# Performance work log

Measured on AMD Instinct MI355X. Metric: run time of the kernel, lower is better.

The kernel has to match this reference:

```python
"""Two-layer hybrid decoder trunk with sandwich RMSNorm.

Layer 0 (even): one combined input projection feeds two parallel head groups,
  A = chunked gated DeltaNet (short causal conv on q/k/v, per-head decay, delta rule)
  B = S5-style complex-diagonal SSM (groups of 16 channels -> 64 complex states, ZOH,
      associative scan, Re(C x) + D u, GELU + half-GLU).
  Each group output is multiplied by its own SiLU gate path; outputs are concatenated
  and sent through one output projection.
Layer 1 (odd): short gated convolution mixer C, y = B * conv3(C * h), SiLU gate path,
  output projection.
Every sub-layer: x <- x + RMSNorm_post(mixer(RMSNorm_pre(x))).
Input x: (BATCH, SEQ, D_MODEL) float32. Output: (BATCH, SEQ, D_MODEL).
"""
import math
import jax
import jax.numpy as jnp
from jax import lax
import numpy as np

D_MODEL = 1024
BATCH = 2
SEQ = 8192
DEPTH = 2

N_EVEN = (DEPTH + 1) // 2
N_ODD = DEPTH // 2
RMS_EPS = 1e-6

GDN_HEADS = 8
GDN_DK = 128
GDN_DV = 128
GDN_CONV = 4
GDN_CHUNK = 64
GDN_QK = GDN_HEADS * GDN_DK
GDN_V = GDN_HEADS * GDN_DV

S5_WIDTH = D_MODEL
S5_GROUP = 16
S5_GROUPS = S5_WIDTH // S5_GROUP
S5_STATE = 64
S5_MIN_NEG = 1e-4

EVEN_SIZES = (2 * GDN_QK + GDN_V, GDN_V, GDN_HEADS, GDN_HEADS, S5_WIDTH, S5_WIDTH)
EVEN_PROJ = sum(EVEN_SIZES)
EVEN_MIX = GDN_V + S5_WIDTH

SC_WIDTH = 2 * D_MODEL
SC_CONV = 3


def rms_norm(x, w):
    xf = x.astype(jnp.float32)
    xf = xf * lax.rsqrt(jnp.mean(xf * xf, axis=-1, keepdims=True) + RMS_EPS)
    return (xf * w.astype(jnp.float32)).astype(x.dtype)


def l2_normalize(x):
    return x * lax.rsqrt(jnp.sum(x * x, axis=-1, keepdims=True) + RMS_EPS)


def causal_dwconv(x, w):
    k, c = w.shape
    return lax.conv_general_dilated(
        x, w[:, None, :], window_strides=(1,), padding=[(k - 1, 0)],
        dimension_numbers=("NWC", "WIO", "NWC"), feature_group_count=c)


def split_cols(t, sizes):
    idx = [int(i) for i in np.cumsum(sizes)[:-1]]
    return jnp.split(t, idx, axis=-1)


def gated_delta_rule_chunked(q, k, v, beta, g):
    """q,k: (B,S,H,Dk)  v: (B,S,H,Dv)  beta,g: (B,S,H) float32; g is log-decay (<=0).
    S_t = exp(g_t) S_{t-1} (I - beta_t k_t k_t^T) + beta_t k_t v_t^T,  o_t = S_t^T q_t."""
    bsz, s, h, dk = q.shape
    dv = v.shape[-1]
    c = GDN_CHUNK
    n = s // c

    def to_chunks(t):
        t = t.reshape((bsz, n, c, h) + t.shape[3:])
        return jnp.moveaxis(t, 3, 1)

    q, k, v, beta, g = (to_chunks(t) for t in (q, k, v, beta, g))
    gc = jnp.cumsum(g, axis=-1)
    causal = jnp.tril(jnp.ones((c, c), dtype=bool))
    strict = jnp.tril(jnp.ones((c, c), dtype=bool), -1)
    decay = jnp.exp(jnp.where(causal, gc[..., :, None] - gc[..., None, :], -jnp.inf))
    kb = k * beta[..., None]
    lower = jnp.where(strict, jnp.einsum("bhncd,bhnmd->bhncm", kb, k) * decay, 0.0)
    eye = jnp.eye(c, dtype=jnp.float32)
    rhs = jnp.concatenate([v * beta[..., None], kb * jnp.exp(gc)[..., None]], axis=-1)
    sol = lax.linalg.triangular_solve(lower + eye, rhs, left_side=True, lower=True,
                                      unit_diagonal=True)
    u_c, w_c = sol[..., :dv], sol[..., dv:]
    attn = jnp.einsum("bhncd,bhnmd->bhncm", q, k) * decay
    q_dec = q * jnp.exp(gc)[..., None]
    k_dec = k * jnp.exp(gc[..., -1:] - gc)[..., None]
    g_last = jnp.exp(gc[..., -1])

    def step(state, xs):
        q_n, a_n, u_n, w_n, k_n, gl_n = xs
        v_new = u_n - jnp.einsum("bhcd,bhde->bhce", w_n, state)
        o_n = (jnp.einsum("bhcd,bhde->bhce", q_n, state)
               + jnp.einsum("bhcm,bhme->bhce", a_n, v_new))
        state = state * gl_n[..., None, None] + jnp.einsum("bhcd,bhce->bhde", k_n, v_new)
        return state, o_n

    xs = tuple(jnp.moveaxis(t, 2, 0) for t in (q_dec, attn, u_c, w_c, k_dec, g_last))
    state0 = jnp.zeros((bsz, h, dk, dv), jnp.float32)
    _, o = lax.scan(step, state0, xs)
    return o.transpose(1, 0, 3, 2, 4).reshape(bsz, s, h, dv)


def _complex_affine_combine(e1, e2):
    a1r, a1i, b1r, b1i = e1
    a2r, a2i, b2r, b2i = e2
    return (a2r * a1r - a2i * a1i,
            a2r * a1i + a2i * a1r,
            a2r * b1r - a2i * b1i + b2r,
            a2r * b1i + a2i * b1r + b2i)


def s5_ssm(u, lam_re, lam_im, b_re, b_im, c_re, c_im, log_dt, d):
    """u: (B,S,W). Per group g: x_t = Abar x_{t-1} + Bbar u_t (complex, 64 states),
    y_t = Re(C x_t) + D u_t."""
    bsz, s, _ = u.shape
    f32 = jnp.float32
    uf = u.astype(f32).reshape(bsz, s, S5_GROUPS, S5_GROUP)
    lr = jnp.minimum(lam_re.astype(f32), -S5_MIN_NEG)
    li = lam_im.astype(f32)
    dt = jnp.exp(log_dt.astype(f32))[:, None]
    mag = jnp.exp(lr * dt)
    ab_re = mag * jnp.cos(li * dt)
    ab_im = mag * jnp.sin(li * dt)
    den = lr * lr + li * li
    nr, ni = ab_re - 1.0, ab_im
    f_re = (nr * lr + ni * li) / den
    f_im = (ni * lr - nr * li) / den
    br, bi = b_re.astype(f32), b_im.astype(f32)
    bb_re = f_re[..., None] * br - f_im[..., None] * bi
    bb_im = f_re[..., None] * bi + f_im[..., None] * br
    bu_re = jnp.einsum("bsgh,gph->bsgp", uf, bb_re)
    bu_im = jnp.einsum("bsgh,gph->bsgp", uf, bb_im)
    a_re = jnp.broadcast_to(ab_re, (1, s, S5_GROUPS, S5_STATE))
    a_im = jnp.broadcast_to(ab_im, (1, s, S5_GROUPS, S5_STATE))
    _, _, x_re, x_im = lax.associative_scan(
        _complex_affine_combine, (a_re, a_im, bu_re, bu_im), axis=1)
    y = (jnp.einsum("bsgp,ghp->bsgh", x_re, c_re.astype(f32))
         - jnp.einsum("bsgp,ghp->bsgh", x_im, c_im.astype(f32)))
    y = y.reshape(bsz, s, S5_WIDTH) + d.astype(f32) * u.astype(f32)
    return y.astype(u.dtype)


def even_mixer(h, w_in, conv_w, a_log, dt_bias, gdn_norm_w, lam_re, lam_im,
               b_re, b_im, c_re, c_im, log_dt, s5_d, w_glu, w_out):
    bsz, s, _ = h.shape
    f32 = jnp.float32
    proj = h @ w_in
    qkv, z_a, b_raw, a_raw, u, z_b = split_cols(proj, EVEN_SIZES)
    qkv = jax.nn.silu(causal_dwconv(qkv, conv_w))
    q, k, v = split_cols(qkv, (GDN_QK, GDN_QK, GDN_V))
    q = l2_normalize(q.astype(f32).reshape(bsz, s, GDN_HEADS, GDN_DK)) * (GDN_DK ** -0.5)
    k = l2_normalize(k.astype(f32).reshape(bsz, s, GDN_HEADS, GDN_DK))
    v = v.astype(f32).reshape(bsz, s, GDN_HEADS, GDN_DV)
    beta = jax.nn.sigmoid(b_raw.astype(f32))
    g = -jnp.exp(a_log.astype(f32)) * jax.nn.softplus(a_raw.astype(f32) + dt_bias.astype(f32))
    o = gated_delta_rule_chunked(q, k, v, beta, g)
    o = rms_norm(o, gdn_norm_w).reshape(bsz, s, GDN_V).astype(h.dtype)
    y_a = o * jax.nn.silu(z_a)
    y = jax.nn.gelu(s5_ssm(u, lam_re, lam_im, b_re, b_im, c_re, c_im, log_dt, s5_d))
    y = y * jax.nn.sigmoid(y @ w_glu)
    y_b = y * jax.nn.silu(z_b)
    return jnp.concatenate([y_a, y_b], axis=-1) @ w_out


def odd_mixer(h, w_in, conv_w, w_out):
    gb, gc, hv, z = split_cols(h @ w_in, (SC_WIDTH, SC_WIDTH, SC_WIDTH, SC_WIDTH))
    y = gb * causal_dwconv(gc * hv, conv_w)
    return (y * jax.nn.silu(z)) @ w_out


def setup_inputs(seed: int = 0) -> dict:
    key = jax.random.key(seed)
    ks = jax.random.split(key, 24)
    f32 = jnp.float32
    nrm = lambda k, shp, sc: jax.random.normal(k, shp, f32) * sc
    log_lo, log_hi = math.log(1e-3), math.log(1e-1)
    dt0 = jnp.exp(jax.random.uniform(ks[5], (N_EVEN, GDN_HEADS), f32, log_lo, log_hi))
    lam_im0 = jnp.pi * jnp.arange(S5_STATE, dtype=f32)
    return {
        "x": nrm(ks[0], (BATCH, SEQ, D_MODEL), 1.0),
        "norm_pre": 1.0 + nrm(ks[1], (DEPTH, D_MODEL), 0.02),
        "norm_post": 1.0 + nrm(ks[2], (DEPTH, D_MODEL), 0.02),
        "w_in_even": nrm(ks[3], (N_EVEN, D_MODEL, EVEN_PROJ), D_MODEL ** -0.5),
        "conv_qkv": nrm(ks[4], (N_EVEN, GDN_CONV, 2 * GDN_QK + GDN_V), GDN_CONV ** -0.5),
        "a_log": jnp.log(jax.random.uniform(ks[6], (N_EVEN, GDN_HEADS), f32, 1.0, 16.0)),
        "dt_bias": dt0 + jnp.log(-jnp.expm1(-dt0)),
        "gdn_norm_w": 1.0 + nrm(ks[7], (N_EVEN, GDN_DV), 0.02),
        "s5_lam_re": -0.5 + nrm(ks[8], (N_EVEN, S5_GROUPS, S5_STATE), 1e-3),
        "s5_lam_im": lam_im0 + nrm(ks[9], (N_EVEN, S5_GROUPS, S5_STATE), 1e-3),
        "s5_b_re": nrm(ks[10], (N_EVEN, S5_GROUPS, S5_STATE, S5_GROUP), (2 * S5_GROUP) ** -0.5),
        "s5_b_im": nrm(ks[11], (N_EVEN, S5_GROUPS, S5_STATE, S5_GROUP), (2 * S5_GROUP) ** -0.5),
        "s5_c_re": nrm(ks[12], (N_EVEN, S5_GROUPS, S5_GROUP, S5_STATE), S5_STATE ** -0.5),
        "s5_c_im": nrm(ks[13], (N_EVEN, S5_GROUPS, S5_GROUP, S5_STATE), S5_STATE ** -0.5),
        "s5_log_dt": jax.random.uniform(ks[14], (N_EVEN, S5_GROUPS), f32, log_lo, log_hi),
        "s5_d": nrm(ks[15], (N_EVEN, S5_WIDTH), 1.0),
        "w_glu": nrm(ks[16], (N_EVEN, S5_WIDTH, S5_WIDTH), S5_WIDTH ** -0.5),
        "w_out_even": nrm(ks[17], (N_EVEN, EVEN_MIX, D_MODEL), EVEN_MIX ** -0.5),
        "w_in_odd": nrm(ks[18], (N_ODD, D_MODEL, 4 * SC_WIDTH), D_MODEL ** -0.5),
        "conv_short": nrm(ks[19], (N_ODD, SC_CONV, SC_WIDTH), SC_CONV ** -0.5),
        "w_out_odd": nrm(ks[20], (N_ODD, SC_WIDTH, D_MODEL), SC_WIDTH ** -0.5),
    }


def reference(x, norm_pre, norm_post, w_in_even, conv_qkv, a_log, dt_bias, gdn_norm_w,
              s5_lam_re, s5_lam_im, s5_b_re, s5_b_im, s5_c_re, s5_c_im, s5_log_dt, s5_d,
              w_glu, w_out_even, w_in_odd, conv_short, w_out_odd):
    for layer in range(DEPTH):
        i = layer // 2
        h = rms_norm(x, norm_pre[layer])
        if layer % 2 == 0:
            y = even_mixer(h, w_in_even[i], conv_qkv[i], a_log[i], dt_bias[i], gdn_norm_w[i],
                           s5_lam_re[i], s5_lam_im[i], s5_b_re[i], s5_b_im[i],
                           s5_c_re[i], s5_c_im[i], s5_log_dt[i], s5_d[i],
                           w_glu[i], w_out_even[i])
        else:
            y = odd_mixer(h, w_in_odd[i], conv_short[i], w_out_odd[i])
        x = x + rms_norm(y, norm_post[layer]).astype(x.dtype)
    return x
```

## Files before the change

### kernel.hip

```cpp
#include <hip/hip_runtime.h>
#include <hip/hip_cooperative_groups.h>
#include <cstdio>
namespace cg = cooperative_groups;

#define LAS __attribute__((address_space(3)))
typedef unsigned short bf16_t;
typedef short bf16x8 __attribute__((ext_vector_type(8)));
typedef float f32x4 __attribute__((ext_vector_type(4)));
typedef float f32x16 __attribute__((ext_vector_type(16)));
typedef unsigned u32x4 __attribute__((ext_vector_type(4)));
typedef unsigned u32x2 __attribute__((ext_vector_type(2)));

constexpr int TOK = 16384, DM = 1024, SEQ = 8192;
constexpr int NP1 = 6400;
constexpr int NIT = 2048;

constexpr size_t OFF_WT1 = 0;
constexpr size_t OFF_WTG = OFF_WT1 + (size_t)NP1 * 1024 * 2;
constexpr size_t OFF_WTO0 = OFF_WTG + (size_t)1024 * 1024 * 2;
constexpr size_t OFF_WT2 = OFF_WTO0 + (size_t)1024 * 2048 * 2;
constexpr size_t OFF_WTO1 = OFF_WT2 + (size_t)8192 * 1024 * 2;
constexpr size_t OFF_H = OFF_WTO1 + (size_t)1024 * 2048 * 2;
constexpr size_t OFF_QKV = OFF_H + (size_t)TOK * 1024 * 2;
constexpr size_t OFF_UU = OFF_QKV + (size_t)TOK * 3072 * 2;
// ... 450 lines not shown
                }
#pragma unroll
                for (int j = 0; j < 4; ++j) {
                    float v = y[j] + C.dco * bf2f(ucuro[mt * 4 + j]);
                    const float inner = 0.7978845608028654f * (v + 0.044715f * v * v * v);
                    v = v / (1.0f + __expf(-2.0f * inner));
                    UU[(t0 + 16 * mt + 4 * fq + j) * 1024 + 16 * g + fr] = f2bf(v);
                }
            }
            asm volatile("s_waitcnt lgkmcnt(0)" ::: "memory");
            __builtin_amdgcn_wave_barrier();
        }
    }
}

__device__ __forceinline__ void phase_s5(const Prm& p, unsigned char* lds, int bg) {
    const int b = bg >> 6, g = bg & 63;
    const int tid = threadIdx.x, wv = tid >> 6, lane = tid & 63, n = lane & 31, hh = lane >> 5, fr = lane & 15, fq = lane >> 4;
    bf16_t* sX = (bf16_t*)(lds + wv * 8704);
    float* sXE = (float*)(lds + 8 * 8704);
    bf16_t* UU = (bf16_t*)(p.ws + OFF_UU);
    const float* lam_re = p.in[8]; const float* lam_im = p.in[9]; const float* b_re = p.in[10]; const float* b_im = p.in[11];
    const float* c_re = p.in[12]; const float* c_im = p.in[13];
    S5C C;
    const double dt = exp_d((double)p.in[14][g]);
    float fre[2], fim[2];
#pragma unroll
    for (int tp = 0; tp < 2; ++tp) {
        const int pp = n + 32 * tp;
        const double lr = (double)fminf(lam_re[g * 64 + pp], -1e-4f), li = (double)lam_im[g * 64 + pp];
#pragma unroll
        for (int k = 0; k < 4; ++k) { double sn, cs; sincos_d(li * dt * (k + 1), sn, cs); const double mag = exp_d(lr * dt * (k + 1)); C.ar[tp][k] = (float)(mag * cs); C.ai[tp][k] = (float)(mag * sn); }
        { double sn, cs; sincos_d(li * dt * 512.0, sn, cs); const double mag = exp_d(lr * dt * 512.0); C.a512r[tp] = (float)(mag * cs); C.a512i[tp] = (float)(mag * sn); }
        double sn, cs; sincos_d(li * dt, sn, cs);
        const double mag = exp_d(lr * dt), abr = mag * cs, abi = mag * sn;
        const double den = lr * lr + li * li, nr = abr - 1.0, ni = abi;
        fre[tp] = (float)((nr * lr + ni * li) / den); fim[tp] = (float)((ni * lr - nr * li) / den);
    }
#pragma unroll
    for (int tl = 0; tl < 4; ++tl) {
        const int tp = tl >> 1, ri = tl & 1, pp = n + 32 * tp;
#pragma unroll
        for (int j = 0; j < 8; ++j) {
            const int ch = 8 * hh + j;
            const float br = b_re[(g * 64 + pp) * 16 + ch], bi = b_im[(g * 64 + pp) * 16 + ch];
            const float v = ri == 0 ? fre[tp] * br - fim[tp] * bi : fre[tp] * bi + fim[tp] * br;
            C.BB[tl][j] = (short)f2bf(v);
        }
    }
#pragma unroll
    for (int ks = 0; ks < 4; ++ks)
#pragma unroll
        for (int j = 0; j < 8; ++j) {
            const int k = 32 * ks + 8 * fq + j, pp = k >> 1, ri = k & 1;
            const float v = ri == 0 ? c_re[(g * 16 + fr) * 64 + pp] : -c_im[(g * 16 + fr) * 64 + pp];
            C.CC[ks][j] = (short)f2bf(v);
        }
    C.dco = p.in[15][16 * g + fr];
    for (int rd = 0; rd < 2; ++rd) {
        const int chunk = wv + 8 * rd;
        float st[2][2] = {{0.f, 0.f}, {0.f, 0.f}};
        s5_chunk<false>(C, UU, b, g, chunk, st, sX, lane);
        if (hh == 0) {
#pragma unroll
            for (int tp = 0; tp < 2; ++tp) { sXE[(chunk * 64 + n + 32 * tp) * 2 + 0] = st[tp][0]; sXE[(chunk * 64 + n + 32 * tp) * 2 + 1] = st[tp][1]; }
        }
    }
    __syncthreads();
    for (int rd = 0; rd < 2; ++rd) {
        const int chunk = wv + 8 * rd;
        float st[2][2] = {{0.f, 0.f}, {0.f, 0.f}};
        for (int c2 = 0; c2 < chunk; ++c2) {
#pragma unroll
            for (int tp = 0; tp < 2; ++tp) {
                const float er = sXE[(c2 * 64 + n + 32 * tp) * 2 + 0], ei = sXE[(c2 * 64 + n + 32 * tp) * 2 + 1];
                const float nr = C.a512r[tp] * st[tp][0] - C.a512i[tp] * st[tp][1] + er, ni = C.a512r[tp] * st[tp][1] + C.a512i[tp] * st[tp][0] + ei;
                st[tp][0] = nr; st[tp][1] = ni;
            }
        }
        s5_chunk<true>(C, UU, b, g, chunk, st, sX, lane);
    }
    __syncthreads();
}

__device__ __forceinline__ void phase_gdn_prep(const Prm& p, unsigned char* lds, int it0, int nrounds) {
    const int tid0 = threadIdx.x, hb = tid0 >> 8;
    unsigned char* base = lds + hb * 76800;
    bf16_t* sQ = (bf16_t*)base;
    bf16_t* sK = (bf16_t*)(base + 17408);
    bf16_t* sV = (bf16_t*)(base + 2 * 17408);
    float* sL = (float*)(base + 3 * 17408);
    float* sBeta = (float*)(base + 4 * 17408);
    float* sGc = sBeta + 64; float* sEg = sGc + 64; float* sBE = sEg + 64;
    float* sCW = sBE + 64;
    bf16_t* QKV = (bf16_t*)(p.ws + OFF_QKV); const bf16_t* HALO = (const bf16_t*)(p.ws + OFF_HALO);
    const float* BA = (const float*)(p.ws + OFF_BA); float* GL = (float*)(p.ws + OFF_GL);
    bf16_t* WB = (bf16_t*)(p.ws + OFF_WB); bf16_t* ATT = (bf16_t*)(p.ws + OFF_ATT);
    const float* convw = p.in[4];
    for (int rd = 0; rd < nrounds; ++rd) {
        int tid = tid0; asm volatile("" : "+v"(tid));
        const int ht = tid & 255, hw = (tid >> 6) & 3, lane = tid & 63, fr = lane & 15, fq = lane >> 4;
        const int it = it0 + rd * 2 + hb;
        const int b = it >> 10, h = (it >> 7) & 7, nc = it & 127;
        const size_t tokb = (size_t)b * SEQ + (size_t)nc * 64;
#pragma unroll
        for (int i = 0; i < 6; ++i) { const int idx = ht + 256 * i, s3 = idx >> 9, tap = (idx >> 7) & 3, ch = idx & 127; sCW[idx] = convw[tap * 3072 + s3 * 1024 + h * 128 + ch]; }
        __syncthreads();
        {
            const int t0 = (ht >> 4) * 4, cgp = ht & 15;
#pragma unroll 1
            for (int s = 0; s < 3; ++s) {
                const int col = s * 1024 + h * 128 + cgp * 8;
                u32x4 xr[7];
#pragma unroll
                for (int i = 0; i < 7; ++i) {
                    const int tt = t0 - 3 + i;
                    xr[i] = (u32x4){0u, 0u, 0u, 0u};
                    if (tt >= 0) xr[i] = *(const u32x4*)(QKV + (tokb + tt) * 3072 + col);
                    else if (nc > 0) xr[i] = *(const u32x4*)(HALO + ((size_t)(b * 128 + nc - 1) * 3 + (3 + tt)) * 3072 + col);
                }
                f32x4 w0[4], w1[4];
#pragma unroll
                for (int j = 0; j < 4; ++j) { w0[j] = *(const f32x4*)(sCW + s * 512 + j * 128 + cgp * 8); w1[j] = *(const f32x4*)(sCW + s * 512 + j * 128 + cgp * 8 + 4); }
                float o[4][8], ss[4];
#pragma unroll
                for (int tk = 0; tk < 4; ++tk) {
                    float a[8];
#pragma unroll
                    for (int e = 0; e < 8; ++e) a[e] = 0.f;
#pragma unroll
                    for (int j = 0; j < 4; ++j) {
                        const u32x4 xv = xr[tk + j];
                        a[0] += w0[j][0] * lo2f(xv.x); a[1] += w0[j][1] * hi2f(xv.x); a[2] += w0[j][2] * lo2f(xv.y); a[3] += w0[j][3] * hi2f(xv.y);
                        a[4] += w1[j][0] * lo2f(xv.z); a[5] += w1[j][1] * hi2f(xv.z); a[6] += w1[j][2] * lo2f(xv.w); a[7] += w1[j][3] * hi2f(xv.w);
                    }
                    float acc2 = 0.f;
#pragma unroll
                    for (int e = 0; e < 8; ++e) { const float v = siluf_(a[e]); o[tk][e] = v; acc2 += v * v; }
                    ss[tk] = acc2;
                }
                bf16_t* dst = (s == 0 ? sQ : (s == 1 ? sK : sV)) + t0 * 136 + cgp * 8;
#pragma unroll
                for (int tk = 0; tk < 4; ++tk) {
                    float sc = 1.0f;
                    if (s < 2) { float q = ss[tk]; q += __shfl_xor(q, 1); q += __shfl_xor(q, 2); q += __shfl_xor(q, 4); q += __shfl_xor(q, 8); sc = rsqrtf(q + 1e-6f) * (s == 0 ? 0.08838834764831845f : 1.0f); }
                    u32x4 pk;
                    pk.x = pk2(o[tk][0] * sc, o[tk][1] * sc); pk.y = pk2(o[tk][2] * sc, o[tk][3] * sc); pk.z = pk2(o[tk][4] * sc, o[tk][5] * sc); pk.w = pk2(o[tk][6] * sc, o[tk][7] * sc);
                    *(u32x4*)(dst + tk * 136) = pk;
                }
            }
        }
        if (hw == 0) {
            const size_t tg = tokb + lane;
            const float braw = BA[tg * 16 + h], araw = BA[tg * 16 + 8 + h];
            const float beta = 1.0f / (1.0f + expf(-braw));
            const float xx = araw + p.in[6][h];
            const float sp = xx > 20.f ? xx : log1pf(expf(xx));
            float gg = -expf(p.in[5][h]) * sp;
#pragma unroll
            for (int off = 1; off < 64; off <<= 1) { const float o = __shfl_up(gg, off); if (lane >= off) gg += o; }
            sBeta[lane] = beta; sGc[lane] = gg; sEg[lane] = expf(gg); sBE[lane] = beta * expf(gg);
            if (lane == 63) GL[it] = expf(gg);
        }
        __syncthreads();
        {
            bf16x8 aK[4], aQ[4];
#pragma unroll
            for (int ks = 0; ks < 4; ++ks) { aK[ks] = *(const bf16x8*)(sK + (16 * hw + fr) * 136 + 32 * ks + 8 * fq); aQ[ks] = *(const bf16x8*)(sQ + (16 * hw + fr) * 136 + 32 * ks + 8 * fq); }
#pragma unroll
            for (int nt = 0; nt < 4; ++nt) {
                f32x4 kk = (f32x4){0.f, 0.f, 0.f, 0.f}, qk = (f32x4){0.f, 0.f, 0.f, 0.f};
#pragma unroll
                for (int ks = 0; ks < 4; ++ks) {
                    const bf16x8 bK = *(const bf16x8*)(sK + (16 * nt + fr) * 136 + 32 * ks + 8 * fq);
                    kk = __builtin_amdgcn_mfma_f32_16x16x32_bf16(aK[ks], bK, kk, 0, 0, 0);
                    qk = __builtin_amdgcn_mfma_f32_16x16x32_bf16(aQ[ks], bK, qk, 0, 0, 0);
                }
                const int mcol = 16 * nt + fr; const float gm = sGc[mcol];
#pragma unroll
                for (int j = 0; j < 4; ++j) {
                    const int c = 16 * hw + 4 * fq + j;
                    const float dec = __expf(fminf(sGc[c] - gm, 0.f));
                    sL[c * 68 + mcol] = (mcol < c) ? kk[j] * sBeta[c] * dec : 0.f;
                    ATT[(size_t)it * 4096 + c * 64 + mcol] = f2bf((mcol <= c) ? qk[j] * dec : 0.f);
                }
            }
        }
        __syncthreads();
        {
            float x[64];
            const bool isU = ht < 128; const int jc = ht & 127;
            const bf16_t* src = isU ? sV : sK;
            const float* fac = isU ? sBeta : sBE;
#pragma unroll
            for (int cb = 0; cb < 16; ++cb) {
                float a[4];
#pragma unroll
                for (int r = 0; r < 4; ++r) a[r] = bf2f(src[(4 * cb + r) * 136 + jc]) * fac[4 * cb + r];
#pragma unroll
                for (int m4 = 0; m4 < cb; ++m4)
#pragma unroll
                    for (int r = 0; r < 4; ++r) {
                        const f32x4 l = *(const f32x4*)(sL + (4 * cb + r) * 68 + 4 * m4);
                        a[r] -= l[0] * x[4 * m4] + l[1] * x[4 * m4 + 1] + l[2] * x[4 * m4 + 2] + l[3] * x[4 * m4 + 3];
                    }
                const f32x4 d1 = *(const f32x4*)(sL + (4 * cb + 1) * 68 + 4 * cb), d2 = *(const f32x4*)(sL + (4 * cb + 2) * 68 + 4 * cb), d3 = *(const f32x4*)(sL + (4 * cb + 3) * 68 + 4 * cb);
                x[4 * cb] = a[0];
                x[4 * cb + 1] = a[1] - d1[0] * x[4 * cb];
                x[4 * cb + 2] = a[2] - d2[0] * x[4 * cb] - d2[1] * x[4 * cb + 1];
                x[4 * cb + 3] = a[3] - d3[0] * x[4 * cb] - d3[1] * x[4 * cb + 1] - d3[2] * x[4 * cb + 2];
            }
            if (isU) {
                const int w8 = jc >> 4, nn = jc & 15;
#pragma unroll
                for (int rq = 0; rq < 4; ++rq)
#pragma unroll
                    for (int pc = 0; pc < 2; ++pc) {
                        const int c0 = 32 * pc + 8 * rq;
                        u32x4 o; o.x = pk2(x[c0 + 0], x[c0 + 1]); o.y = pk2(x[c0 + 2], x[c0 + 3]); o.z = pk2(x[c0 + 4], x[c0 + 5]); o.w = pk2(x[c0 + 6], x[c0 + 7]);
                        const int L = ((w8 * 2 + pc) * 64 + rq * 16 + nn) * 8;
                        *(u32x4*)(QKV + (tokb + (L >> 7)) * 3072 + 2048 + h * 128 + (L & 127)) = o;
                    }
            }
            __syncthreads();
            if (!isU) {
                bf16_t* sW2 = (bf16_t*)sL;
#pragma unroll
                for (int c = 0; c < 64; ++c) sW2[c * 136 + jc] = f2bf(-x[c]);
            }
        }
        __syncthreads();
        {
            const bf16_t* sW2 = (const bf16_t*)sL;
#pragma unroll
            for (int i = 0; i < 4; ++i) { const int ch = ht + 256 * i, r = ch >> 4, c8 = (ch & 15) * 8; *(u32x4*)(WB + (size_t)it * 8192 + r * 128 + c8) = *(const u32x4*)(sW2 + r * 136 + c8); }
        }
        {
            const int c = ht >> 2, ds = (ht & 3) * 32; const float eg = sEg[c];
#pragma unroll
            for (int c8 = 0; c8 < 4; ++c8) {
                const u32x4 v = *(const u32x4*)(sQ + c * 136 + ds + c8 * 8); u32x4 o;
                o.x = pk2(lo2f(v.x) * eg, hi2f(v.x) * eg); o.y = pk2(lo2f(v.y) * eg, hi2f(v.y) * eg); o.z = pk2(lo2f(v.z) * eg, hi2f(v.z) * eg); o.w = pk2(lo2f(v.w) * eg, hi2f(v.w) * eg);
                *(u32x4*)(QKV + (tokb + c) * 3072 + h * 128 + ds + c8 * 8) = o;
            }
            const int d = ht >> 1, cs = (ht & 1) * 32; const float gl = sGc[63];
#pragma unroll
            for (int c8 = 0; c8 < 4; ++c8) {
                float v[8];
#pragma unroll
                for (int e = 0; e < 8; ++e) { const int cc = cs + c8 * 8 + e; v[e] = bf2f(sK[cc * 136 + d]) * __expf(gl - sGc[cc]); }
                u32x4 o; o.x = pk2(v[0], v[1]); o.y = pk2(v[2], v[3]); o.z = pk2(v[4], v[5]); o.w = pk2(v[6], v[7]);
                *(u32x4*)(QKV + (tokb + (d >> 1)) * 3072 + 1024 + h * 128 + (d & 1) * 64 + cs + c8 * 8) = o;
            }
        }
        __syncthreads();
    }
}

constexpr int SC_WQ = 32768, SC_KA = 24576, SC_KA0 = 3 * SC_WQ;
static_assert(SC_KA0 + 2 * SC_KA <= LDS_BYTES, "scan LDS layout");
__device__ __forceinline__ bf16x8 pack2(const f32x4& a, const f32x4& b) {
    u32x4 r; r.x = pk2(a[0], a[1]); r.y = pk2(a[2], a[3]); r.z = pk2(b[0], b[1]); r.w = pk2(b[2], b[3]); return __builtin_bit_cast(bf16x8, r);
}
#define MF16(a, b, c) __builtin_amdgcn_mfma_f32_16x16x32_bf16(a, b, c, 0, 0, 0)
#define DMA16(src, dst) __builtin_amdgcn_global_load_lds((const unsigned*)(src), (LAS unsigned*)(dst), 16, 0, 0)
__device__ __forceinline__ void phase_gdn_scan(const Prm& p, LAS unsigned char* lds, int blk) {
    const int tid = threadIdx.x, wv = __builtin_amdgcn_readfirstlane(tid >> 6), lane = tid & 63, n = lane & 15, kq = lane >> 4;
    const int bh = blk & 15, jh = blk >> 4, b = bh >> 3, h = bh & 7;
    const bf16_t* QKV = (const bf16_t*)(p.ws + OFF_QKV); const bf16_t* WB = (const bf16_t*)(p.ws + OFF_WB); const bf16_t* ATT = (const bf16_t*)(p.ws + OFF_ATT);
    const float* GL = (const float*)(p.ws + OFF_GL); bf16_t* O = (bf16_t*)(p.ws + OFF_H);
    const int itb = bh * 128;
    const bf16_t* qkv_b = QKV + (size_t)b * SEQ * 3072;
    if (wv >= 4) {
        const int lw = wv - 4;
        __builtin_amdgcn_s_setprio(3);
        unsigned oW[4], oQ[4], oK[4], oA[2];
#pragma unroll
        for (int i = 0; i < 4; ++i) {
            { const int q = lw * 4 + i, row = 4 * q + (lane >> 4), pg = lane & 15, g = pg ^ ((row & 3) | (((row >> 3) & 3) << 2)); oW[i] = (unsigned)(row * 128 + g * 8); oQ[i] = (unsigned)(row * 3072 + h * 128 + g * 8); }
            { const int q = lw * 4 + i, d = 8 * q + (lane >> 3), pg = lane & 7, g = pg ^ ((d & 3) | (((d >> 3) & 1) << 2)); oK[i] = (unsigned)((d >> 1) * 3072 + 1024 + h * 128 + (d & 1) * 64 + g * 8); }
        }
#pragma unroll
        for (int i = 0; i < 2; ++i) { const int q = lw * 2 + i, c = 8 * q + (lane >> 3), pg = lane & 7, g = pg ^ ((c & 3) | (((c >> 3) & 1) << 2)); oA[i] = (unsigned)(c * 64 + g * 8); }
#define ISSUE_WQ(ck, st) do { const bf16_t* wb_ = WB + (size_t)(itb + (ck)) * 8192; const bf16_t* qb_ = qkv_b + (size_t)(ck) * 64 * 3072; LAS unsigned char* d_ = lds + (st) * SC_WQ + lw * 4096; \
        _Pragma("unroll") for (int i = 0; i < 4; ++i) { DMA16(wb_ + oW[i], d_ + i * 1024); DMA16(qb_ + oQ[i], d_ + 16384 + i * 1024); } } while (0)
#define ISSUE_KA(ck, st) do { const bf16_t* qb_ = qkv_b + (size_t)(ck) * 64 * 3072; const bf16_t* ab_ = ATT + (size_t)(itb + (ck)) * 4096; LAS unsigned char* d_ = lds + SC_KA0 + (st) * SC_KA; \
        _Pragma("unroll") for (int i = 0; i < 4; ++i) DMA16(qb_ + oK[i], d_ + (lw * 4 + i) * 1024); \
        _Pragma("unroll") for (int i = 0; i < 2; ++i) DMA16(ab_ + oA[i], d_ + 16384 + (lw * 2 + i) * 1024); } while (0)
        ISSUE_WQ(0, 0); ISSUE_KA(0, 0); ISSUE_WQ(1, 1);
        asm volatile("s_waitcnt vmcnt(0)" ::: "memory"); __builtin_amdgcn_s_barrier(); asm volatile("" ::: "memory");
        int s3 = 2;
        for (int nc = 0; nc < 128; ++nc) {
            const int c1 = nc + 1 < 128 ? nc + 1 : 127, c2 = nc + 2 < 128 ? nc + 2 : 127;
            ISSUE_KA(c1, (nc + 1) & 1);
            ISSUE_WQ(c2, s3);
            s3 = s3 == 2 ? 0 : s3 + 1;
            asm volatile("s_waitcnt vmcnt(8)" ::: "memory");
            __builtin_amdgcn_s_barrier(); asm volatile("" ::: "memory");
        }
        asm volatile("s_waitcnt vmcnt(0)" ::: "memory");
        __builtin_amdgcn_s_setprio(0);
#undef ISSUE_WQ
#undef ISSUE_KA
    } else {
        const float gl0 = GL[itb + lane], gl1 = GL[itb + 64 + lane];
        f32x4 S[8];
#pragma unroll
        for (int dt = 0; dt < 8; ++dt) S[dt] = (f32x4){0.f, 0.f, 0.f, 0.f};
        const int e = 64 * jh + 16 * wv + n;
        unsigned uo[2];
#pragma unroll
        for (int pc = 0; pc < 2; ++pc) { const int L = (((4 * jh + wv) * 2 + pc) * 64 + lane) * 8; uo[pc] = (unsigned)((L >> 7) * 3072 + 2048 + h * 128 + (L & 127)); }
        u32x4 ua[2], ub[2];
#pragma unroll
        for (int pc = 0; pc < 2; ++pc) { ua[pc] = *(const u32x4*)(qkv_b + uo[pc]); ub[pc] = *(const u32x4*)(qkv_b + (size_t)64 * 3072 + uo[pc]); }
        const int rowb = 8 * (n >> 2) + (n & 3), swk = (n & 3) | (((n >> 2) & 1) << 2);
        unsigned offW[4], offK[2];
#pragma unroll
        for (int ks = 0; ks < 4; ++ks) offW[ks] = (unsigned)(rowb * 256 + (((4 * ks + kq) ^ n) << 4));
#pragma unroll
        for (int k2 = 0; k2 < 2; ++k2) offK[k2] = (unsigned)(rowb * 128 + (((4 * k2 + kq) ^ swk) << 4));
        asm volatile("s_waitcnt lgkmcnt(0)" ::: "memory"); __builtin_amdgcn_s_barrier(); asm volatile("" ::: "memory");
        int s3 = 0;
        for (int nc = 0; nc < 128; ++nc) {
            const LAS unsigned char* sWQ = lds + s3 * SC_WQ; const LAS unsigned char* sKA = lds + SC_KA0 + (nc & 1) * SC_KA;
            s3 = s3 == 2 ? 0 : s3 + 1;
            const float gl = __builtin_bit_cast(float, __builtin_amdgcn_readlane(__builtin_bit_cast(int, nc < 64 ? gl0 : gl1), nc & 63));
            f32x4 V[4], Oa[4];
#pragma unroll
            for (int pc = 0; pc < 2; ++pc) {
                const u32x4 uu = ua[pc];
                V[2 * pc] = (f32x4){lo2f(uu.x), hi2f(uu.x), lo2f(uu.y), hi2f(uu.y)}; V[2 * pc + 1] = (f32x4){lo2f(uu.z), hi2f(uu.z), lo2f(uu.w), hi2f(uu.w)};
                ua[pc] = ub[pc];
            }
            { const int c2 = nc + 2 < 128 ? nc + 2 : 127; const bf16_t* ubase = qkv_b + (size_t)c2 * 64 * 3072;
#pragma unroll
              for (int pc = 0; pc < 2; ++pc) ub[pc] = *(const u32x4*)(ubase + uo[pc]); }
#pragma unroll
            for (int ct = 0; ct < 4; ++ct) Oa[ct] = (f32x4){0.f, 0.f, 0.f, 0.f};
            bf16x8 fa[2][8];
#define TOFF(t, pitch) ((32 * ((t) >> 1) + 4 * ((t) & 1)) * (pitch))
#define LD_WQ(dst, ks_) do { _Pragma("unroll") for (int mt = 0; mt < 4; ++mt) { dst[mt] = *(const LAS bf16x8*)(sWQ + offW[ks_] + TOFF(mt, 256)); dst[4 + mt] = *(const LAS bf16x8*)(sWQ + 16384 + offW[ks_] + TOFF(mt, 256)); } } while (0)
            LD_WQ(fa[0], 0);
#pragma unroll
            for (int ks = 0; ks < 4; ++ks) {
                if (ks < 3) LD_WQ(fa[(ks + 1) & 1], ks + 1);
                const bf16x8 sb8 = pack2(S[2 * ks], S[2 * ks + 1]);
                __builtin_amdgcn_sched_barrier(0);
#pragma unroll
                for (int mt = 0; mt < 4; ++mt) { V[mt] = MF16(fa[ks & 1][mt], sb8, V[mt]); Oa[mt] = MF16(fa[ks & 1][4 + mt], sb8, Oa[mt]); }
                __builtin_amdgcn_sched_barrier(0);
            }
#undef LD_WQ
            bf16x8 fb[2][12];
#define LD_AK(dst, k2_) do { _Pragma("unroll") for (int mt = 0; mt < 4; ++mt) dst[mt] = *(const LAS bf16x8*)(sKA + 16384 + offK[k2_] + TOFF(mt, 128)); \
                             _Pragma("unroll") for (int dt = 0; dt < 8; ++dt) dst[4 + dt] = *(const LAS bf16x8*)(sKA + offK[k2_] + TOFF(dt, 128)); } while (0)
            LD_AK(fb[0], 0);
            bf16x8 Vb[2];
            Vb[0] = pack2(V[0], V[1]); Vb[1] = pack2(V[2], V[3]);
#pragma unroll
            for (int dt = 0; dt < 8; ++dt) S[dt] *= gl;
#pragma unroll
            for (int k2 = 0; k2 < 2; ++k2) {
                if (k2 < 1) LD_AK(fb[1], 1);
                __builtin_amdgcn_sched_barrier(0);
#pragma unroll
                for (int mt = 0; mt < 4; ++mt) Oa[mt] = MF16(fb[k2][mt], Vb[k2], Oa[mt]);
#pragma unroll
                for (int dt = 0; dt < 8; ++dt) S[dt] = MF16(fb[k2][4 + dt], Vb[k2], S[dt]);
                __builtin_amdgcn_sched_barrier(0);
            }
#undef LD_AK
#undef TOFF
            bf16_t* obase = O + (size_t)(itb + nc) * 8192 + e * 64 + 8 * kq;
#pragma unroll
            for (int pc = 0; pc < 2; ++pc) *(u32x4*)(obase + 32 * pc) = pack8(Oa[2 * pc], Oa[2 * pc + 1]);
            asm volatile("s_waitcnt lgkmcnt(0)" ::: "memory"); __builtin_amdgcn_s_barrier(); asm volatile("" ::: "memory");
        }
    }
    __syncthreads();
}

__device__ __forceinline__ void phase_ya(const Prm& p, unsigned char* lds) {
    const bf16_t* OT = (const bf16_t*)(p.ws + OFF_H); bf16_t* SZA = (bf16_t*)p.out;
    const float* gw = p.in[7];
    bf16_t* sT = (bf16_t*)lds;
    float* sPart = (float*)(lds + 16384);
    const int tid = threadIdx.x, w = tid >> 6, c = tid & 63;
    for (int it = blockIdx.x; it < NIT; it += gridDim.x) {
        const int b = it >> 10, h = (it >> 7) & 7, nc = it & 127;
        const size_t tok = (size_t)b * SEQ + (size_t)nc * 64 + c;
#pragma unroll
        for (int i = 0; i < 2; ++i) { const int ch = tid + 512 * i; *(u32x4*)(sT + ch * 8) = *(const u32x4*)(OT + (size_t)it * 8192 + ch * 8); }
        const u32x4 z0 = *(const u32x4*)(SZA + tok * 1024 + h * 128 + 16 * w), z1 = *(const u32x4*)(SZA + tok * 1024 + h * 128 + 16 * w + 8);
        __syncthreads();
        float o[16]; float ss = 0.f;
#pragma unroll
        for (int j = 0; j < 16; ++j) { o[j] = bf2f(sT[(16 * w + j) * 64 + c]); ss += o[j] * o[j]; }
        sPart[w * 64 + c] = ss;
        __syncthreads();
        float tot = 0.f;
#pragma unroll
        for (int k = 0; k < 8; ++k) tot += sPart[k * 64 + c];
        const float rstd = rsqrtf(tot * (1.0f / 128.0f) + 1e-6f);
        const unsigned zz[8] = {z0.x, z0.y, z0.z, z0.w, z1.x, z1.y, z1.z, z1.w};
        unsigned r[8];
#pragma unroll
        for (int j = 0; j < 8; ++j)
            r[j] = pk2(o[2 * j] * rstd * gw[16 * w + 2 * j] * lo2f(zz[j]), o[2 * j + 1] * rstd * gw[16 * w + 2 * j + 1] * hi2f(zz[j]));
        *(u32x4*)(SZA + tok * 1024 + h * 128 + 16 * w) = (u32x4){r[0], r[1], r[2], r[3]};
        *(u32x4*)(SZA + tok * 1024 + h * 128 + 16 * w + 8) = (u32x4){r[4], r[5], r[6], r[7]};
        __syncthreads();
    }
}
__device__ __forceinline__ void phase_conv3(const Prm& p) {
    const bf16_t* P = (const bf16_t*)(p.ws + OFF_P); bf16_t* Q = (bf16_t*)(p.ws + OFF_Q); const float* cw = p.in[19];
    const int nth = gridDim.x * 512;
    for (int idx = blockIdx.x * 512 + threadIdx.x; idx < TOK * 256; idx += nth) {
        const int t = idx >> 8, c8 = (idx & 255) * 8, ts = t & (SEQ - 1);
        const u32x4 z4 = (u32x4){0u, 0u, 0u, 0u};
        const u32x4 p0 = *(const u32x4*)(P + (size_t)t * 2048 + c8);
        const u32x4 p1 = ts >= 1 ? *(const u32x4*)(P + (size_t)(t - 1) * 2048 + c8) : z4;
        const u32x4 p2 = ts >= 2 ? *(const u32x4*)(P + (size_t)(t - 2) * 2048 + c8) : z4;
        const u32x4 q = *(const u32x4*)(Q + (size_t)t * 2048 + c8);
        float r[8];
        const unsigned pa[4] = {p0.x, p0.y, p0.z, p0.w}, pb[4] = {p1.x, p1.y, p1.z, p1.w}, pc[4] = {p2.x, p2.y, p2.z, p2.w}, qa[4] = {q.x, q.y, q.z, q.w};
#pragma unroll
        for (int e = 0; e < 4; ++e) {
            const int c = c8 + 2 * e;
            r[2 * e] = lo2f(qa[e]) * (cw[c] * lo2f(pc[e]) + cw[2048 + c] * lo2f(pb[e]) + cw[4096 + c] * lo2f(pa[e]));
            r[2 * e + 1] = hi2f(qa[e]) * (cw[c + 1] * hi2f(pc[e]) + cw[2048 + c + 1] * hi2f(pb[e]) + cw[4096 + c + 1] * hi2f(pa[e]));
        }
        u32x4 o; o.x = pk2(r[0], r[1]); o.y = pk2(r[2], r[3]); o.z = pk2(r[4], r[5]); o.w = pk2(r[6], r[7]);
        *(u32x4*)(Q + (size_t)t * 2048 + c8) = o;
    }
}

#define XB_TMO      128
#define XB_XCNT(j)  (256  + 64 * (j))
#define XB_XSUB(j)  (1280 + 64 * (j))
#define XB_XGEN(j)  (2304 + 64 * (j))
#define XB_TOP      3328
#define XB_TOPGEN   3392
#define XCD_BAR_WORDS 3456
#define XB_SPIN_CAP (1u << 18)

__device__ __forceinline__ unsigned xb_ld(unsigned* p)              { return __hip_atomic_load(p, __ATOMIC_RELAXED, __HIP_MEMORY_SCOPE_AGENT); }
__device__ __forceinline__ unsigned xb_add(unsigned* p, unsigned v) { return __hip_atomic_fetch_add(p, v, __ATOMIC_RELAXED, __HIP_MEMORY_SCOPE_AGENT); }
__device__ __forceinline__ unsigned xb_xcc_id() { return (unsigned)__builtin_amdgcn_s_getreg((3 << 11) | 20) & 0xFu; }
#define XB_SPIN(cond, bar) do { unsigned _sp = 0; while (cond) { __builtin_amdgcn_s_sleep(1); \
    if ((++_sp & 255u) == 0u) { if (xb_ld(&(bar)[XB_TMO])) break; if (_sp > XB_SPIN_CAP) { atomicAdd(&(bar)[XB_TMO], 1u); break; } } } } while (0)

struct XcdBarrier {
    unsigned* bar; unsigned x;
    volatile LAS unsigned* st;
};

__device__ __forceinline__ XcdBarrier xcd_barrier_post(unsigned* bar, volatile LAS unsigned* st) {
    XcdBarrier b; b.bar = bar; b.x = xb_xcc_id(); b.st = st;
    if (threadIdx.x == 0) (void)xb_add(&bar[XB_XCNT(b.x)], 1u);
    return b;
}
__device__ __forceinline__ void xcd_barrier_complete(unsigned* bar, unsigned x, unsigned& nloc, unsigned& nx) {
    const unsigned G = gridDim.x * gridDim.y * gridDim.z;
    unsigned sum, cnt, mine, sp = 0u;
    for (;;) {
        sum = 0u; cnt = 0u; mine = 0u;
#pragma unroll
        for (unsigned j = 0; j < 16; ++j) { const unsigned c = xb_ld(&bar[XB_XCNT(j)]); sum += c; cnt += (c > 0u) ? 1u : 0u; mine = (j == x) ? c : mine; }
        if (sum == G) break;
        __builtin_amdgcn_s_sleep(1);
        if ((++sp & 255u) == 0u) { if (xb_ld(&bar[XB_TMO])) break; if (sp > XB_SPIN_CAP) { atomicAdd(&bar[XB_TMO], 1u); break; } }
    }
    nloc = mine > 0u ? mine : 1u; nx = cnt > 0u ? cnt : 1u;
}

__device__ __forceinline__ void xcd_barrier(const XcdBarrier& b) {
    asm volatile("s_waitcnt vmcnt(0)" ::: "memory");
    __syncthreads();
    if (threadIdx.x == 0) {
        unsigned* bar = b.bar;
        __builtin_amdgcn_s_waitcnt(0);
        unsigned nloc = b.st[0], nx = b.st[1];
        if (nloc == 0u) { xcd_barrier_complete(bar, b.x, nloc, nx); b.st[0] = nloc; b.st[1] = nx; }
        const unsigned old = xb_add(&bar[XB_XSUB(b.x)], 1u);
        const unsigned gen = old / nloc;
        if (old + 1u == (gen + 1u) * nloc) {
            __builtin_amdgcn_fence(__ATOMIC_RELEASE, "agent");
            asm volatile("s_waitcnt vmcnt(0)" ::: "memory");
            const unsigned og = xb_add(&bar[XB_TOP], 1u);
            const unsigned tg = og / nx;
            if (og + 1u == (tg + 1u) * nx) xb_add(&bar[XB_TOPGEN], 1u);
            else XB_SPIN(xb_ld(&bar[XB_TOPGEN]) == tg, bar);
            __builtin_amdgcn_fence(__ATOMIC_ACQUIRE, "agent");
            xb_add(&bar[XB_XGEN(b.x)], 1u);
            asm volatile("s_waitcnt vmcnt(0)" ::: "memory");
        } else {
            XB_SPIN(xb_ld(&bar[XB_XGEN(b.x)]) == gen, bar);
            __builtin_amdgcn_fence(__ATOMIC_ACQUIRE, "agent");
            asm volatile("s_waitcnt vmcnt(0)" ::: "memory");
        }
    }
    __syncthreads();
}

constexpr int NPHASE = 11;
#define REP_GEMM 1
#define REP_SYNC 1
#define REP_SCAN 1
#define SCAN_PROBE 1
#define REP_P0 1
#ifndef PHM
#define PHM 0x7FF
#endif
__global__ void __launch_bounds__(512, 2) mega(Prm p) {
    extern __shared__ __attribute__((aligned(16))) unsigned char shm[];
    LAS unsigned char* lds3 = (LAS unsigned char*)shm;
    unsigned char* ws = p.ws;
    volatile LAS unsigned* xst = (volatile LAS unsigned*)(lds3 + LDS_BYTES);
    if (threadIdx.x == 0) { xst[0] = 0u; xst[1] = 0u; }
    __syncthreads();
    XcdBarrier xb{};
    const bool multi = (p.ph_hi - p.ph_lo) > 1;
    if (multi) xb = xcd_barrier_post((unsigned*)(ws + OFF_BAR), xst);
    if (p.ph_lo < 0) cg::this_grid().sync();
#define PH_BEGIN(i) if (((PHM >> (i)) & 1) && p.ph_lo <= (i) && (i) < p.ph_hi) { if ((i) > p.ph_lo) { xcd_barrier(xb); if (REP_SYNC > 1) xcd_barrier(xb); } pg8::StaticOrder S; (void)S;
#define PH_END }
    PH_BEGIN(0)
        for (int rep = 0; rep < REP_P0; ++rep) {
        phase_convert(p, shm, 0, 1856, gridDim.x, blockIdx.x);
        phase_rmsnorm_x(p.in[0], p.in[1], (bf16_t*)(ws + OFF_H)); __syncthreads(); }
    PH_END
    PH_BEGIN(1)
        pg8::Gemm g{(const bf16_t*)(ws + OFF_H), (const bf16_t*)(ws + OFF_WT1), TOK, NP1, 1024, (const bf16_t*)(ws + OFF_H), 1024, 64};
        Epi1 E{(bf16_t*)(ws + OFF_QKV), (bf16_t*)p.out, (bf16_t*)(ws + OFF_UU), (bf16_t*)p.out + (size_t)TOK * 1024, (float*)(ws + OFF_BA), (bf16_t*)(ws + OFF_HALO)};
        S.init(TOK, NP1, gridDim.x, blockIdx.x); for (int rep = 0; rep < REP_GEMM; ++rep) { pg8::gemm_phase(lds3, g, S, E); __syncthreads(); }
    PH_END
    PH_BEGIN(2)
        {
            unsigned* ctr = (unsigned*)(ws + OFF_BAR) + 3600;
            volatile LAS unsigned* sIt = xst + 2;
            for (;;) {
                if (threadIdx.x == 0) sIt[0] = __hip_atomic_fetch_add(ctr, 2u, __ATOMIC_RELAXED, __HIP_MEMORY_SCOPE_AGENT);
                __syncthreads();
                const unsigned it0 = sIt[0];
                __syncthreads();
                if (it0 >= (unsigned)NIT) break;
                phase_gdn_prep(p, shm, (int)it0, 1);
            }
        }
    PH_END
    PH_BEGIN(3)
        if (blockIdx.x < 32) phase_gdn_scan(p, lds3, blockIdx.x);
        else {
            const int ob = blockIdx.x - 32, nob = gridDim.x - 32;
            if (ob < 128) phase_s5(p, shm, ob);
            {
                unsigned* cnt = (unsigned*)(ws + OFF_BAR) + 3700;
                asm volatile("s_waitcnt vmcnt(0)" ::: "memory");
                __syncthreads();
                if (threadIdx.x == 0) {
                    __builtin_amdgcn_fence(__ATOMIC_RELEASE, "agent");
                    asm volatile("s_waitcnt vmcnt(0)" ::: "memory");
                    __hip_atomic_fetch_add(cnt, 1u, __ATOMIC_RELAXED, __HIP_MEMORY_SCOPE_AGENT);
                    unsigned sp = 0;
                    while (__hip_atomic_load(cnt, __ATOMIC_RELAXED, __HIP_MEMORY_SCOPE_AGENT) < (unsigned)nob) { __builtin_amdgcn_s_sleep(2); if (++sp > (1u << 22)) break; }
                    __builtin_amdgcn_fence(__ATOMIC_ACQUIRE, "agent");
                    asm volatile("s_waitcnt vmcnt(0)" ::: "memory");
                }
                __syncthreads();
            }
            pg8::Gemm g{(const bf16_t*)(ws + OFF_UU), (const bf16_t*)(ws + OFF_WTG), TOK, 1024, 1024, (const bf16_t*)(ws + OFF_UU), 1024, 64};
            EpiGlu E{(const bf16_t*)(ws + OFF_UU), (bf16_t*)p.out + (size_t)TOK * 1024};
            S.init(TOK, 1024, nob, ob); pg8::gemm_phase(lds3, g, S, E);
            __syncthreads();
            if (ob >= 32) phase_convert(p, shm, 1856, 4928, nob - 32, ob - 32);
        }
    PH_END
    PH_BEGIN(4)
        phase_ya(p, shm);
    PH_END
    PH_BEGIN(5)
        pg8::Gemm g{(const bf16_t*)p.out, (const bf16_t*)(ws + OFF_WTO0), TOK, 1024, 2048, (const bf16_t*)p.out + (size_t)TOK * 1024, 1024, 16};
        EpiB16 E{(bf16_t*)(ws + OFF_QKV)};
        S.init(TOK, 1024, gridDim.x, blockIdx.x); for (int rep = 0; rep < REP_GEMM; ++rep) { pg8::gemm_phase(lds3, g, S, E); __syncthreads(); }
    PH_END
    PH_BEGIN(6)
        phase_post<true>(p.in[0], (const bf16_t*)(ws + OFF_QKV), p.in[2], p.out, p.in[1] + 1024, (bf16_t*)(ws + OFF_H));
    PH_END
    PH_BEGIN(7)
        pg8::Gemm g{(const bf16_t*)(ws + OFF_H), (const bf16_t*)(ws + OFF_WT2), TOK, 8192, 1024, (const bf16_t*)(ws + OFF_H), 1024, 64};
        Epi2 E{(bf16_t*)(ws + OFF_P), (bf16_t*)(ws + OFF_Q)};
        S.init(TOK, 8192, gridDim.x, blockIdx.x); for (int rep = 0; rep < REP_GEMM; ++rep) { pg8::gemm_phase(lds3, g, S, E); __syncthreads(); }
    PH_END
    PH_BEGIN(8)
        phase_conv3(p);
    PH_END
    PH_BEGIN(9)
        pg8::Gemm g{(const bf16_t*)(ws + OFF_Q), (const bf16_t*)(ws + OFF_WTO1), TOK, 1024, 2048, (const bf16_t*)(ws + OFF_Q), 2048, 64};
        EpiB16 E{(bf16_t*)(ws + OFF_P)};
        S.init(TOK, 1024, gridDim.x, blockIdx.x); for (int rep = 0; rep < REP_GEMM; ++rep) { pg8::gemm_phase(lds3, g, S, E); __syncthreads(); }
    PH_END
    PH_BEGIN(10)
        phase_post<false>(p.out, (const bf16_t*)(ws + OFF_P), p.in[2] + 1024, p.out, nullptr, nullptr);
    PH_END
}

#ifndef N_LAUNCH_MODE
#define N_LAUNCH_MODE 1
#endif

extern "C" void kernel_launch(void* const* d_in, const int* in_sizes, int n_in, void* d_out, int out_size, void* d_ws, size_t ws_size, hipStream_t stream) {
    static int ready = 0;
    if (!ready) {
        if (n_in != 21 || ws_size < WS_END || out_size != TOK * DM) { fprintf(stderr, "kernel_launch: unexpected shapes (n_in %d ws %zu out %d)\n", n_in, ws_size, out_size); ready = -1; return; }
        if (hipFuncSetAttribute((const void*)mega, hipFuncAttributeMaxDynamicSharedMemorySize, LDS_BYTES + 16) != hipSuccess) { fprintf(stderr, "kernel_launch: hipFuncSetAttribute failed\n"); ready = -1; return; }
        ready = 1;
    }
    if (ready < 0) return;
    Prm p{};
    for (int i = 0; i < 21; ++i) p.in[i] = (const float*)d_in[i];
    p.out = (float*)d_out; p.ws = (unsigned char*)d_ws;
#if N_LAUNCH_MODE == 1
    p.ph_lo = 0; p.ph_hi = NPHASE;
    void* args[] = {&p};
    if (hipMemsetAsync((unsigned char*)d_ws + OFF_BAR, 0, 16384, stream) != hipSuccess) { fprintf(stderr, "memset failed\n"); return; }
    hipError_t e = hipLaunchCooperativeKernel((const void*)mega, dim3(256), dim3(512), args, LDS_BYTES + 16, stream);
    if (e != hipSuccess) fprintf(stderr, "cooperative launch failed: %s\n", hipGetErrorString(e));
#else
    for (int ph = 0; ph < NPHASE; ++ph) {
        p.ph_lo = ph; p.ph_hi = ph + 1;
        hipLaunchKernelGGL(mega, dim3(256), dim3(512), LDS_BYTES + 16, stream, p);
    }
#endif
}
```

Measured before the change: 1.188 ms.

## Double GDN scan blocks with half compute waves; register-block conv3 over four tokens

The gated DeltaNet scan now runs on 64 blocks instead of 32. Inside each block only two compute waves do the math, covering half the value columns, while the extra waves just match the barriers. The remaining blocks in that phase, which handle S5, the GLU GEMM and the convert step, shift their offsets to match. Separately, the conv3 phase now processes four consecutive tokens per thread, reusing the overlapping P rows and the conv weights in registers to cut redundant global loads. The scan split trades per-block work for more parallel blocks but leaves fewer blocks for the overlapped GEMM, and idle waves still spin on barriers.

After: 1.186 ms. About the same (-0.2%).

```diff
diff --git a/kernel.hip b/kernel.hip
--- a/kernel.hip
+++ b/kernel.hip
@@ -776,15 +776,17 @@
         __builtin_amdgcn_s_setprio(0);
 #undef ISSUE_WQ
 #undef ISSUE_KA
+    } else if (wv >= 2) {
+        for (int nc = 0; nc < 129; ++nc) { __builtin_amdgcn_s_barrier(); asm volatile("" ::: "memory"); }
     } else {
         const float gl0 = GL[itb + lane], gl1 = GL[itb + 64 + lane];
         f32x4 S[8];
 #pragma unroll
         for (int dt = 0; dt < 8; ++dt) S[dt] = (f32x4){0.f, 0.f, 0.f, 0.f};
-        const int e = 64 * jh + 16 * wv + n;
+        const int e = 32 * jh + 16 * wv + n;
         unsigned uo[2];
 #pragma unroll
-        for (int pc = 0; pc < 2; ++pc) { const int L = (((4 * jh + wv) * 2 + pc) * 64 + lane) * 8; uo[pc] = (unsigned)((L >> 7) * 3072 + 2048 + h * 128 + (L & 127)); }
+        for (int pc = 0; pc < 2; ++pc) { const int L = (((2 * jh + wv) * 2 + pc) * 64 + lane) * 8; uo[pc] = (unsigned)((L >> 7) * 3072 + 2048 + h * 128 + (L & 127)); }
         u32x4 ua[2], ub[2];
 #pragma unroll
         for (int pc = 0; pc < 2; ++pc) { ua[pc] = *(const u32x4*)(qkv_b + uo[pc]); ub[pc] = *(const u32x4*)(qkv_b + (size_t)64 * 3072 + uo[pc]); }
@@ -890,23 +892,28 @@
 __device__ __forceinline__ void phase_conv3(const Prm& p) {
     const bf16_t* P = (const bf16_t*)(p.ws + OFF_P); bf16_t* Q = (bf16_t*)(p.ws + OFF_Q); const float* cw = p.in[19];
     const int nth = gridDim.x * 512;
-    for (int idx = blockIdx.x * 512 + threadIdx.x; idx < TOK * 256; idx += nth) {
-        const int t = idx >> 8, c8 = (idx & 255) * 8, ts = t & (SEQ - 1);
-        const u32x4 z4 = (u32x4){0u, 0u, 0u, 0u};
-        const u32x4 p0 = *(const u32x4*)(P + (size_t)t * 2048 + c8);
-        const u32x4 p1 = ts >= 1 ? *(const u32x4*)(P + (size_t)(t - 1) * 2048 + c8) : z4;
-        const u32x4 p2 = ts >= 2 ? *(const u32x4*)(P + (size_t)(t - 2) * 2048 + c8) : z4;
-        const u32x4 q = *(const u32x4*)(Q + (size_t)t * 2048 + c8);
-        float r[8];
-        const unsigned pa[4] = {p0.x, p0.y, p0.z, p0.w}, pb[4] = {p1.x, p1.y, p1.z, p1.w}, pc[4] = {p2.x, p2.y, p2.z, p2.w}, qa[4] = {q.x, q.y, q.z, q.w};
-#pragma unroll
-        for (int e = 0; e < 4; ++e) {
-            const int c = c8 + 2 * e;
-            r[2 * e] = lo2f(qa[e]) * (cw[c] * lo2f(pc[e]) + cw[2048 + c] * lo2f(pb[e]) + cw[4096 + c] * lo2f(pa[e]));
-            r[2 * e + 1] = hi2f(qa[e]) * (cw[c + 1] * hi2f(pc[e]) + cw[2048 + c + 1] * hi2f(pb[e]) + cw[4096 + c + 1] * hi2f(pa[e]));
-        }
-        u32x4 o; o.x = pk2(r[0], r[1]); o.y = pk2(r[2], r[3]); o.z = pk2(r[4], r[5]); o.w = pk2(r[6], r[7]);
-        *(u32x4*)(Q + (size_t)t * 2048 + c8) = o;
+    for (int idx = blockIdx.x * 512 + threadIdx.x; idx < (TOK / 4) * 256; idx += nth) {
+        const int t0 = (idx >> 8) * 4, c8 = (idx & 255) * 8;
+        const bool first = (t0 & (SEQ - 1)) == 0;
+        u32x4 pr[6], qr[4];
+#pragma unroll
+        for (int i = 0; i < 6; ++i) pr[i] = (i < 2 && first) ? (u32x4){0u, 0u, 0u, 0u} : *(const u32x4*)(P + (size_t)(t0 - 2 + i) * 2048 + c8);
+#pragma unroll
+        for (int i = 0; i < 4; ++i) qr[i] = *(const u32x4*)(Q + (size_t)(t0 + i) * 2048 + c8);
+        float w0[8], w1[8], w2[8];
+#pragma unroll
+        for (int e = 0; e < 8; ++e) { w0[e] = cw[c8 + e]; w1[e] = cw[2048 + c8 + e]; w2[e] = cw[4096 + c8 + e]; }
+#pragma unroll
+        for (int i = 0; i < 4; ++i) {
+            const unsigned pa[4] = {pr[i + 2].x, pr[i + 2].y, pr[i + 2].z, pr[i + 2].w}, pb[4] = {pr[i + 1].x, pr[i + 1].y, pr[i + 1].z, pr[i + 1].w}, pc[4] = {pr[i].x, pr[i].y, pr[i].z, pr[i].w};
+            const unsigned qa[4] = {qr[i].x, qr[i].y, qr[i].z, qr[i].w};
+            unsigned o[4];
+#pragma unroll
+            for (int e = 0; e < 4; ++e)
+                o[e] = pk2(lo2f(qa[e]) * (w0[2 * e] * lo2f(pc[e]) + w1[2 * e] * lo2f(pb[e]) + w2[2 * e] * lo2f(pa[e])),
+                           hi2f(qa[e]) * (w0[2 * e + 1] * hi2f(pc[e]) + w1[2 * e + 1] * hi2f(pb[e]) + w2[2 * e + 1] * hi2f(pa[e])));
+            *(u32x4*)(Q + (size_t)(t0 + i) * 2048 + c8) = (u32x4){o[0], o[1], o[2], o[3]};
+        }
     }
 }
 
@@ -1025,9 +1032,9 @@
         }
     PH_END
     PH_BEGIN(3)
-        if (blockIdx.x < 32) phase_gdn_scan(p, lds3, blockIdx.x);
+        if (blockIdx.x < 64) phase_gdn_scan(p, lds3, blockIdx.x);
         else {
-            const int ob = blockIdx.x - 32, nob = gridDim.x - 32;
+            const int ob = blockIdx.x - 64, nob = gridDim.x - 64;
             if (ob < 128) phase_s5(p, shm, ob);
             {
                 unsigned* cnt = (unsigned*)(ws + OFF_BAR) + 3700;
@@ -1048,7 +1055,7 @@
             EpiGlu E{(const bf16_t*)(ws + OFF_UU), (bf16_t*)p.out + (size_t)TOK * 1024};
             S.init(TOK, 1024, nob, ob); pg8::gemm_phase(lds3, g, S, E);
             __syncthreads();
-            if (ob >= 32) phase_convert(p, shm, 1856, 4928, nob - 32, ob - 32);
+            if (ob >= 64) phase_convert(p, shm, 1856, 4928, nob - 64, ob - 64);
         }
     PH_END
     PH_BEGIN(4)
```
